# Optimization experiments

Measured on AMD Instinct MI355X. Metric: run time of the kernel, lower is better.

The kernel has to match this reference:

```python
"""Hybrid decoder trunk: two consecutive layers of an interleaved + parallel hybrid.

Even layers: macaron half-FFN -> [sliding-window GQA with sinks || chunked causal gMLP spatial gating]
(one combined input projection, head-group outputs concatenated into one output projection)
-> memory cross-attention -> macaron half-FFN.
Odd layers: macaron half-FFN -> causal multi-scale pooling mixer -> memory cross-attention -> macaron half-FFN.
Every sub-layer is sandwich-normalised: x <- x + w * RMSNorm_post(f(RMSNorm_pre(x))).

Inputs : x (BATCH, SEQ, D_MODEL) float32, mem (BATCH, 256, D_MODEL) float32, plus parameters.
Output : (BATCH, SEQ, D_MODEL).
"""
import jax, jax.numpy as jnp
from jax import lax

D_MODEL = 2048
BATCH = 4
SEQ = 4096
DEPTH = 2

MEM_LEN = 256
EPS = 1e-6
HEAD_DIM = 64
N_Q_HEADS = 16
N_KV_HEADS = 2
Q_PER_KV = N_Q_HEADS // N_KV_HEADS
ATTN_WIDTH = N_Q_HEADS * HEAD_DIM
KV_WIDTH = N_KV_HEADS * HEAD_DIM
WINDOW = 128
BLOCK = 128
ROPE_DIM = HEAD_DIM // 4
ROPE_THETA = 500000.0
SGU_GROUPS = 8
SGU_WIDTH = D_MODEL // 2
SGU_GROUP_DIM = SGU_WIDTH // SGU_GROUPS
CHUNK = 128
IN_WIDTH = ATTN_WIDTH + 2 * KV_WIDTH + 2 * SGU_WIDTH
MIX_WIDTH = ATTN_WIDTH + SGU_WIDTH
POOL_WINDOWS = (2, 4, 8, 16)
N_POOL_GROUPS = len(POOL_WINDOWS)
POOL_GROUP_DIM = D_MODEL // N_POOL_GROUPS
X_HEADS = 4
X_HEAD_DIM = 128
X_WIDTH = X_HEADS * X_HEAD_DIM
D_FF = 5632
N_NORMS = 8
N_EVEN = (DEPTH + 1) // 2
N_ODD = DEPTH // 2


def rms_norm(x, g):
    xf = x.astype(jnp.float32)
    y = xf * lax.rsqrt(jnp.mean(xf * xf, axis=-1, keepdims=True) + EPS)
    return (y * g.astype(jnp.float32)).astype(x.dtype)


def swiglu(h, wg, wu, wd):
    return (jax.nn.silu(h @ wg) * (h @ wu)) @ wd


def rope_tables(seq):
    half = ROPE_DIM // 2
    inv = ROPE_THETA ** (-jnp.arange(half, dtype=jnp.float32) * 2.0 / ROPE_DIM)
    ang = jnp.arange(seq, dtype=jnp.float32)[:, None] * inv[None, :]
    return jnp.cos(ang)[:, None, :], jnp.sin(ang)[:, None, :]


def partial_rope(x, cos, sin):
    xf = x.astype(jnp.float32)
    half = ROPE_DIM // 2
    x1 = xf[..., :half]
    x2 = xf[..., half:ROPE_DIM]
    rot = jnp.concatenate([x1 * cos - x2 * sin, x2 * cos + x1 * sin, xf[..., ROPE_DIM:]], axis=-1)
    return rot.astype(x.dtype)


def swa_sink_attention(q, k, v, sinks):
    b, s = q.shape[0], q.shape[1]
    nb = s // BLOCK
    qb = q.reshape(b, nb, BLOCK, N_KV_HEADS, Q_PER_KV, HEAD_DIM)
    pad = ((0, 0), (BLOCK, 0), (0, 0), (0, 0))
    kp = jnp.pad(k, pad).reshape(b, nb + 1, BLOCK, N_KV_HEADS, HEAD_DIM)
    vp = jnp.pad(v, pad).reshape(b, nb + 1, BLOCK, N_KV_HEADS, HEAD_DIM)
    kb = jnp.concatenate([kp[:, :-1], kp[:, 1:]], axis=2)
    vb = jnp.concatenate([vp[:, :-1], vp[:, 1:]], axis=2)
    scores = jnp.einsum('bnqhgd,bnkhd->bnhgqk', qb, kb,
                        preferred_element_type=jnp.float32) * (HEAD_DIM ** -0.5)
    qi = jnp.arange(BLOCK)[:, None]
    kj = jnp.arange(2 * BLOCK)[None, :]
    rel = qi + BLOCK - kj
    band = (rel >= 0) & (rel < WINDOW)
    not_pad = (jnp.arange(nb)[:, None, None] > 0) | (kj >= BLOCK)[None]
    valid = band[None] & not_pad
    scores = jnp.where(valid[None, :, None, None], scores, jnp.float32(-1e30))
    sink = jnp.broadcast_to(
        sinks.astype(jnp.float32).reshape(N_KV_HEADS, Q_PER_KV)[None, None, :, :, None, None],
        scores.shape[:-1] + (1,))
    probs = jax.nn.softmax(jnp.concatenate([scores, sink], axis=-1), axis=-1)[..., :-1]
    out = jnp.einsum('bnhgqk,bnkhd->bnqhgd', probs.astype(v.dtype), vb)
    return out.reshape(b, s, ATTN_WIDTH)


def chunked_spatial_gating(u, v, ln_g, ln_b, w_s, b_s):
    b, s = u.shape[0], u.shape[1]
    nc = s // CHUNK
    vf = v.astype(jnp.float32)
    mu = jnp.mean(vf, axis=-1, keepdims=True)
    var = jnp.mean(jnp.square(vf - mu), axis=-1, keepdims=True)
    vn = ((vf - mu) * lax.rsqrt(var + EPS) * ln_g.astype(jnp.float32) + ln_b.astype(jnp.float32)).astype(v.dtype)
    vc = vn.reshape(b, nc, CHUNK, SGU_GROUPS, SGU_GROUP_DIM)
    causal = jnp.tril(jnp.ones((CHUNK, CHUNK), dtype=w_s.dtype))
    mixed = jnp.einsum('gij,bnjgc->bnigc', w_s * causal[None], vc) \
        + jnp.transpose(b_s)[None, None, :, :, None]
    return u * mixed.reshape(b, s, SGU_WIDTH).astype(u.dtype)


def attn_sgu_mixer(h, w_in, w_out, sinks, ln_g, ln_b, w_s, b_s, cos, sin):
    b, s = h.shape[0], h.shape[1]
    z = h @ w_in
    o1 = ATTN_WIDTH
    o2 = o1 + KV_WIDTH
    o3 = o2 + KV_WIDTH
    o4 = o3 + SGU_WIDTH
    q = partial_rope(z[..., :o1].reshape(b, s, N_Q_HEADS, HEAD_DIM), cos, sin)
    k = partial_rope(z[..., o1:o2].reshape(b, s, N_KV_HEADS, HEAD_DIM), cos, sin)
    v = z[..., o2:o3].reshape(b, s, N_KV_HEADS, HEAD_DIM)
    attn = swa_sink_attention(q, k, v, sinks)
    gate = chunked_spatial_gating(jax.nn.gelu(z[..., o3:o4]), jax.nn.gelu(z[..., o4:]), ln_g, ln_b, w_s, b_s)
    return jnp.concatenate([attn, gate], axis=-1) @ w_out


def multiscale_pool_mixer(h, pool_w, pool_scale):
    b, s = h.shape[0], h.shape[1]
    hf = h.astype(jnp.float32).reshape(b, s, N_POOL_GROUPS, POOL_GROUP_DIM)
    cs = jnp.cumsum(hf, axis=1)
    count = jnp.arange(1, s + 1, dtype=jnp.float32)
    outs = []
    for gi, w in enumerate(POOL_WINDOWS):
        c = cs[:, :, gi]
        prev = jnp.pad(c, ((0, 0), (w, 0), (0, 0)))[:, :s]
        mean = (c - prev) / jnp.minimum(count, jnp.float32(w))[None, :, None]
        outs.append(mean - hf[:, :, gi])
    pooled = jnp.stack(outs, axis=2).astype(h.dtype)
    y = jnp.einsum('bsgc,gcd->bsgd', pooled, pool_w).reshape(b, s, D_MODEL)
    return y * pool_scale


def memory_cross_attention(h, mem_n, wq, wk, wv, wo):
    b, s = h.shape[0], h.shape[1]
    m = mem_n.shape[1]
    q = (h @ wq).reshape(b, s, X_HEADS, X_HEAD_DIM)
    k = (mem_n @ wk).reshape(b, m, X_HEADS, X_HEAD_DIM)
    v = (mem_n @ wv).reshape(b, m, X_HEADS, X_HEAD_DIM)
    sc = jnp.einsum('bshd,bmhd->bhsm', q, k, preferred_element_type=jnp.float32) * (X_HEAD_DIM ** -0.5)
    p = jax.nn.softmax(sc, axis=-1)
    o = jnp.einsum('bhsm,bmhd->bshd', p.astype(v.dtype), v).reshape(b, s, X_WIDTH)
    return o @ wo


def setup_inputs(seed: int = 0) -> dict:
    key = jax.random.key(seed)
    ks = jax.random.split(key, 24)
    f32 = jnp.float32

    def w(k, shape, fan_in):
        return jax.random.normal(k, shape, f32) * (fan_in ** -0.5)

    return {
        "x": jax.random.normal(ks[0], (BATCH, SEQ, D_MODEL), f32),
        "mem": jax.random.normal(ks[1], (BATCH, MEM_LEN, D_MODEL), f32),
        "norms": 1.0 + 0.1 * jax.random.normal(ks[2], (DEPTH, N_NORMS, D_MODEL), f32),
        "mem_norm": 1.0 + 0.1 * jax.random.normal(ks[3], (DEPTH, D_MODEL), f32),
        "ffn1_wg": w(ks[4], (DEPTH, D_MODEL, D_FF), D_MODEL),
        "ffn1_wu": w(ks[5], (DEPTH, D_MODEL, D_FF), D_MODEL),
        "ffn1_wd": w(ks[6], (DEPTH, D_FF, D_MODEL), D_FF),
        "ffn2_wg": w(ks[7], (DEPTH, D_MODEL, D_FF), D_MODEL),
        "ffn2_wu": w(ks[8], (DEPTH, D_MODEL, D_FF), D_MODEL),
        "ffn2_wd": w(ks[9], (DEPTH, D_FF, D_MODEL), D_FF),
        "x_wq": w(ks[10], (DEPTH, D_MODEL, X_WIDTH), D_MODEL),
        "x_wk": w(ks[11], (DEPTH, D_MODEL, X_WIDTH), D_MODEL),
        "x_wv": w(ks[12], (DEPTH, D_MODEL, X_WIDTH), D_MODEL),
        "x_wo": w(ks[13], (DEPTH, X_WIDTH, D_MODEL), X_WIDTH),
        "mix_w_in": w(ks[14], (N_EVEN, D_MODEL, IN_WIDTH), D_MODEL),
        "mix_w_out": w(ks[15], (N_EVEN, MIX_WIDTH, D_MODEL), MIX_WIDTH),
        "attn_sinks": 0.5 * jax.random.normal(ks[16], (N_EVEN, N_Q_HEADS), f32),
        "sgu_ln_g": 1.0 + 0.1 * jax.random.normal(ks[17], (N_EVEN, SGU_WIDTH), f32),
        "sgu_ln_b": 0.02 * jax.random.normal(ks[18], (N_EVEN, SGU_WIDTH), f32),
        "sgu_w": w(ks[19], (N_EVEN, SGU_GROUPS, CHUNK, CHUNK), CHUNK),
        "sgu_b": 1.0 + 0.1 * jax.random.normal(ks[20], (N_EVEN, SGU_GROUPS, CHUNK), f32),
        "pool_w": w(ks[21], (N_ODD, N_POOL_GROUPS, POOL_GROUP_DIM, POOL_GROUP_DIM), POOL_GROUP_DIM),
        "pool_scale": 1.0 + 0.2 * jax.random.normal(ks[22], (N_ODD, D_MODEL), f32),
    }


def reference(x, mem, norms, mem_norm, ffn1_wg, ffn1_wu, ffn1_wd, ffn2_wg, ffn2_wu, ffn2_wd,
              x_wq, x_wk, x_wv, x_wo, mix_w_in, mix_w_out, attn_sinks, sgu_ln_g, sgu_ln_b,
              sgu_w, sgu_b, pool_w, pool_scale):
    cos, sin = rope_tables(x.shape[1])
    for layer in range(DEPTH):
        g = norms[layer]
        h = rms_norm(x, g[0])
        x = x + 0.5 * rms_norm(swiglu(h, ffn1_wg[layer], ffn1_wu[layer], ffn1_wd[layer]), g[1])
        h = rms_norm(x, g[2])
        i = layer // 2
        if layer % 2 == 0:
            m = attn_sgu_mixer(h, mix_w_in[i], mix_w_out[i], attn_sinks[i], sgu_ln_g[i], sgu_ln_b[i],
                               sgu_w[i], sgu_b[i], cos, sin)
        else:
            m = multiscale_pool_mixer(h, pool_w[i], pool_scale[i])
        x = x + rms_norm(m, g[3])
        h = rms_norm(x, g[4])
        mem_n = rms_norm(mem, mem_norm[layer])
        x = x + rms_norm(memory_cross_attention(h, mem_n, x_wq[layer], x_wk[layer], x_wv[layer], x_wo[layer]), g[5])
        h = rms_norm(x, g[6])
        x = x + 0.5 * rms_norm(swiglu(h, ffn2_wg[layer], ffn2_wu[layer], ffn2_wd[layer]), g[7])
    return x
```

## Files before the change

kernel.hip:

```cpp
#include <hip/hip_runtime.h>
#include <hip/hip_cooperative_groups.h>
#include <cstdio>
#include <cstdint>
#include <cmath>
namespace cg = cooperative_groups;

#define LAS __attribute__((address_space(3)))
#define GAS __attribute__((address_space(1)))
typedef unsigned short bf16_t;
typedef short bf16x8 __attribute__((ext_vector_type(8)));
typedef short s16x4 __attribute__((ext_vector_type(4)));
typedef float f32x4 __attribute__((ext_vector_type(4)));
typedef float f32x2 __attribute__((ext_vector_type(2)));
typedef unsigned u32x4 __attribute__((ext_vector_type(4)));
typedef unsigned u32x2 __attribute__((ext_vector_type(2)));

constexpr int MTOK = 16384, DM = 2048, DFF = 5632, SEQ = 4096, MEMROWS = 1024;
constexpr int INW = 3328;
constexpr float EPS = 1e-6f;

constexpr size_t MiB = 1u << 20;
constexpr size_t WS_CNT  = 16384;
constexpr size_t WS_ROPE = 1 * MiB;
constexpr size_t WS_XB   = 2 * MiB;
// ... 257 lines not shown
                    xv[ai][m][bj] = *(const GAS u32x4*)((const GAS bf16_t*)XB + ((size_t)u.pm * BM + ai * HALF + wr * 64 + m * 16 + fr) * DM + col0 + bj * HALF);
        exchange_wait(u, wid, lane, 0, wgt);
#pragma unroll
        for (int ai = 0; ai < 2; ++ai)
#pragma unroll
            for (int bj = 0; bj < 2; ++bj)
                xv[ai][3][bj] = *(const GAS u32x4*)((const GAS bf16_t*)XB + ((size_t)u.pm * BM + ai * HALF + wr * 64 + 3 * 16 + fr) * DM + col0 + bj * HALF);
        f32x4 gp[2][2];
#pragma unroll
        for (int bj = 0; bj < 2; ++bj)
#pragma unroll
            for (int n = 0; n < 2; ++n) gp[bj][n] = *(const GAS f32x4*)((const GAS float*)g_post + col0 + bj * HALF + 4 * n);
#pragma unroll
        for (int ai = 0; ai < 2; ++ai)
#pragma unroll
            for (int m = 0; m < 4; ++m) {
                const int r = ai * HALF + wr * 64 + m * 16 + fr; const float sr = S[r];
                const size_t off = ((size_t)u.pm * BM + r) * DM + col0;
#pragma unroll
                for (int bj = 0; bj < 2; ++bj) {
                    const u32x4 xw = xv[ai][m][bj];
                    const f32x4 x0 = (f32x4){bflo(xw.x), bfhi(xw.x), bflo(xw.y), bfhi(xw.y)}, x1 = (f32x4){bflo(xw.z), bfhi(xw.z), bflo(xw.w), bfhi(xw.w)};
                    const f32x4 o0 = x0 + acc[ai][bj][m][0] * gp[bj][0] * sr, o1 = x1 + acc[ai][bj][m][1] * gp[bj][1] * sr;
                    acc[ai][bj][m][0] = o0; acc[ai][bj][m][1] = o1;
                    if (OUT) { *(GAS f32x4*)((GAS float*)OUT + off + bj * HALF) = o0; *(GAS f32x4*)((GAS float*)OUT + off + bj * HALF + 4) = o1; }
                    else { u32x4 w; w.x = cvt_pk_bf16(o0[0], o0[1]); w.y = cvt_pk_bf16(o0[2], o0[3]); w.z = cvt_pk_bf16(o1[0], o1[1]); w.w = cvt_pk_bf16(o1[2], o1[3]);
                           *(GAS u32x4*)((GAS bf16_t*)XB + off + bj * HALF) = w; }
                }
            }
        if (!OUT) publish(acc, u, wr, wc, fr, fq, wid, lane);
    }
};

template <class Epi, class Sched, bool HALFN = false>
__device__ __forceinline__ void gemm_phase(LAS unsigned char* lds, const Gemm g, const Sched& S, const Epi& E) {
    const int tid = fresh_tid(), wid = __builtin_amdgcn_readfirstlane(tid >> 6), lane = tid & 63, wr = wid >> 2, wc = wid & 3, fr = lane & 15, fq = lane >> 4;
    const int nt = g.K / BK;
    unsigned voffA[2], voffB[2];
#pragma unroll
    for (int i = 0; i < 2; ++i) { int R, C; stage_rc(tid * 16 + i * 8192, R, C); const int Rb = (R & ~31) + perm32(R & 31);
        voffA[i] = (unsigned)(R * g.lda + C) * 2u; voffB[i] = (unsigned)(Rb * g.ldb + C) * 2u; }
    const size_t kstep = (size_t)(BK * 2);
    const size_t hA = (size_t)HALF * g.lda * 2, hB = (size_t)HALF * g.ldb * 2, tA = 2 * hA, tB = HALFN ? hB : 2 * hB;
    const unsigned ldsw = (unsigned)wid * 1024u;
    const int aoff = lds_byte(wr * 64 + fr, fq * 8), boff = lds_byte(wc * 32 + fr, fq * 8);
#define PG8_SA(b, h) (((b) * 2 + (h)) * HTB)
#define PG8_SB(b, h) ((4 + (b) * 2 + (h)) * HTB)
#define PG8_STAGE(bufoff, gbase, voff) do { _Pragma("unroll") for (int _i = 0; _i < 2; ++_i) \
        __builtin_amdgcn_global_load_lds((const GAS unsigned*)((const GAS char*)(gbase) + (voff)[_i]), (LAS unsigned*)(lds + (bufoff) + ldsw + _i * 8192), 16, 0, 0); } while (0)
#define PG8_LDA(dst, b, h) do { _Pragma("unroll") for (int m = 0; m < 4; ++m) _Pragma("unroll") for (int k = 0; k < 2; ++k) dst[m][k] = *(const LAS bf16x8*)(lds + PG8_SA(b, h) + aoff + m * 2048 + k * 1024); } while (0)
#define PG8_LDB(dst, b, h) do { _Pragma("unroll") for (int n = 0; n < 2; ++n) _Pragma("unroll") for (int k = 0; k < 2; ++k) dst[n][k] = *(const LAS bf16x8*)(lds + PG8_SB(b, h) + boff + n * 2048 + k * 1024); } while (0)
#define PG8_MMA(ai, bj, At, Bt) do { __builtin_amdgcn_s_setprio(1); _Pragma("unroll") for (int m = 0; m < 4; ++m) _Pragma("unroll") for (int n = 0; n < 2; ++n) _Pragma("unroll") for (int k = 0; k < 2; ++k) \
        acc[ai][bj][m][n] = __builtin_amdgcn_mfma_f32_16x16x32_bf16(Bt[n][k], At[m][k], acc[ai][bj][m][n], 0, 0, 0); __builtin_amdgcn_s_setprio(0); } while (0)
#define PG8_WAIT_V(n) asm volatile("s_waitcnt vmcnt(" #n ")" ::: "memory")
#define PG8_WAIT_L(n) asm volatile("s_waitcnt lgkmcnt(" #n ")" ::: "memory")
#define PG8_BAR __builtin_amdgcn_s_barrier()
#define PG8_SCHED __builtin_amdgcn_sched_barrier(0)
    Unit cur, nxt; int ui = 0;
    if (!S.next(0, cur)) return;
    cur.ord = 0;
    f32x4 acc[2][2][4][2];
#pragma unroll
    for (int a = 0; a < 2; ++a)
#pragma unroll
        for (int b = 0; b < 2; ++b)
#pragma unroll
            for (int m = 0; m < 4; ++m)
#pragma unroll
                for (int n = 0; n < 2; ++n) acc[a][b][m][n] = (f32x4){0.f, 0.f, 0.f, 0.f};
    bf16x8 At[4][2], B0[2][2], B1[2][2];
    const GAS char* cA = (const GAS char*)g.A + (size_t)cur.pm * tA + (size_t)(cur.pn >> g.a_shift) * g.a_stride;
    const GAS char* cB = (const GAS char*)g.Bt + (size_t)cur.pn * tB;
    PG8_STAGE(PG8_SB(0, 0), cB, voffB); PG8_STAGE(PG8_SB(0, 1), cB + hB, voffB); PG8_STAGE(PG8_SA(0, 0), cA, voffA); PG8_STAGE(PG8_SA(0, 1), cA + hA, voffA);
    if (wr == 1) PG8_BAR;
    PG8_WAIT_V(2); PG8_BAR;
    PG8_STAGE(PG8_SB(1, 0), cB + kstep, voffB); PG8_STAGE(PG8_SA(1, 0), cA + kstep, voffA); PG8_STAGE(PG8_SB(1, 1), cB + hB + kstep, voffB);
    PG8_WAIT_V(6); PG8_BAR;
    for (;;) {
        const bool has_next = S.next(ui + 1, nxt); nxt.ord = ui + 1;
        const GAS char* nA = has_next ? (const GAS char*)g.A + (size_t)nxt.pm * tA + (size_t)(nxt.pn >> g.a_shift) * g.a_stride : cA;
        const GAS char* nB = has_next ? (const GAS char*)g.Bt + (size_t)nxt.pn * tB : cB;
        for (int t = 0; t < nt; t += 2) {
            const bool last = (t == nt - 2);
            const GAS char* a1 = cA + (size_t)(t + 1) * kstep;
            const GAS char* a2 = last ? nA : cA + (size_t)(t + 2) * kstep; const GAS char* b2 = last ? nB : cB + (size_t)(t + 2) * kstep;
            const GAS char* a3 = a2 + kstep; const GAS char* b3 = b2 + kstep;
            PG8_LDB(B0, 0, 0); if constexpr (!HALFN) PG8_LDB(B1, 0, 1); PG8_SCHED; PG8_LDA(At, 0, 0); PG8_STAGE(PG8_SA(1, 1), a1 + hA, voffA);
            PG8_WAIT_V(8); PG8_WAIT_L(0); PG8_BAR; PG8_MMA(0, 0, At, B0); if constexpr (!HALFN) PG8_MMA(0, 1, At, B1); PG8_BAR; PG8_SCHED;
            PG8_LDA(At, 0, 1); PG8_STAGE(PG8_SB(0, 0), b2, voffB); PG8_STAGE(PG8_SB(0, 1), b2 + hB, voffB); PG8_STAGE(PG8_SA(0, 0), a2, voffA);
            PG8_WAIT_V(8); PG8_WAIT_L(0); PG8_BAR; PG8_MMA(1, 0, At, B0); if constexpr (!HALFN) PG8_MMA(1, 1, At, B1); PG8_BAR; PG8_SCHED;
            PG8_LDB(B0, 1, 0); if constexpr (!HALFN) PG8_LDB(B1, 1, 1); PG8_SCHED; PG8_LDA(At, 1, 0); PG8_STAGE(PG8_SA(0, 1), a2 + hA, voffA);
            PG8_WAIT_V(8); PG8_WAIT_L(0); PG8_BAR; PG8_MMA(0, 0, At, B0); if constexpr (!HALFN) PG8_MMA(0, 1, At, B1); PG8_BAR; PG8_SCHED;
            PG8_LDA(At, 1, 1); PG8_STAGE(PG8_SB(1, 0), b3, voffB); PG8_STAGE(PG8_SB(1, 1), b3 + hB, voffB); PG8_STAGE(PG8_SA(1, 0), a3, voffA);
            PG8_WAIT_V(8); PG8_WAIT_L(0); PG8_BAR; PG8_MMA(1, 0, At, B0); if constexpr (!HALFN) PG8_MMA(1, 1, At, B1); PG8_BAR; PG8_SCHED;
        }
        if (wr == 0) PG8_BAR;
        E(acc, cur, wr, wc, fr, fq);
        if (!has_next) break;
#pragma unroll
        for (int a = 0; a < 2; ++a)
#pragma unroll
            for (int b = 0; b < 2; ++b)
#pragma unroll
                for (int m = 0; m < 4; ++m)
#pragma unroll
                    for (int n = 0; n < 2; ++n) acc[a][b][m][n] = (f32x4){0.f, 0.f, 0.f, 0.f};
// ... 101 lines not shown
            vva[c] = *(const GAS u32x4*)(zr + 1152 + kvh * 64 + ch * 8);
            x1a[c] = *(const GAS u32x4*)(zr + 1024 + kvh * 64); x2a[c] = *(const GAS u32x4*)(zr + 1024 + kvh * 64 + 8);
            const GAS f32x4* tp = (const GAS f32x4*)(rope + (size_t)(okp ? pos : 0) * 8);
#pragma unroll
            for (int p = 0; p < 4; ++p) tba[c][p] = tp[p];
        }
        asm volatile("" ::: "memory");
#pragma unroll
        for (int c = 0; c < 4; ++c) {
            const int idx = tid + 512 * c, key = idx >> 3, ch = idx & 7;
            const bool okp = (blk * 128 - 128 + key) >= 0;
            u32x4 r1, r2; rope_rot_t(x1a[c], x2a[c], tba[c], r1, r2);
            u32x4 kv = ch == 0 ? r1 : (ch == 1 ? r2 : kva[c]), vv = vva[c];
            if (!okp) { kv = (u32x4){0u, 0u, 0u, 0u}; vv = (u32x4){0u, 0u, 0u, 0u}; }
            *(LAS u32x4*)(Ks + key * SA_KLD + ch * 8) = kv;
#pragma unroll
            for (int p = 0; p < 4; ++p) { Vt[(ch * 8 + 2 * p) * SA_VLD + key] = (bf16_t)(vv[p] & 0xffffu); Vt[(ch * 8 + 2 * p + 1) * SA_VLD + key] = (bf16_t)(vv[p] >> 16); }
        }
    }
    for (int idx = tid; idx < 64 * 24; idx += 512) Vt[(idx / 24) * SA_VLD + 256 + (idx % 24)] = 0;
    __syncthreads();
    const int hq = kvh * 8 + wid; const float sink = ((const GAS float*)sinks)[hq];
    const int qi = lane & 15, g = lane >> 4;
    for (int qs = 0; qs < 8; ++qs) {
        const int row = tokq + 16 * qs + qi, pos = blk * 128 + 16 * qs + qi;
        const GAS bf16_t* zr = zg + (size_t)row * INW + hq * 64;
        bf16x8 qf0, qf1;
        { const u32x4 x1 = *(const GAS u32x4*)(zr), x2 = *(const GAS u32x4*)(zr + 8); u32x4 r1, r2; rope_rot(x1, x2, rope + (size_t)pos * 8, r1, r2);
          const u32x4 own = *(const GAS u32x4*)(zr + 8 * g);
          const u32x4 sel = g == 0 ? r1 : (g == 1 ? r2 : own); qf0 = __builtin_bit_cast(bf16x8, sel); }
        qf1 = __builtin_bit_cast(bf16x8, *(const GAS u32x4*)(zr + 32 + 8 * g));
        f32x4 s[9];
#pragma unroll
        for (int t3 = 0; t3 < 3; ++t3) {
            bf16x8 ka[3], kb[3];
#pragma unroll
            for (int i = 0; i < 3; ++i) { const LAS bf16_t* kp = Ks + (16 * (qs + 3 * t3 + i) + qi) * SA_KLD + 8 * g; ka[i] = *(const LAS bf16x8*)kp; kb[i] = *(const LAS bf16x8*)(kp + 32); }
            f32x4 acc[3];
#pragma unroll
            for (int i = 0; i < 3; ++i) acc[i] = MFMA16(ka[i], qf0, ((f32x4){0.f, 0.f, 0.f, 0.f}));
#pragma unroll
            for (int i = 0; i < 3; ++i) s[3 * t3 + i] = MFMA16(kb[i], qf1, acc[i]);
            __builtin_amdgcn_sched_barrier(0);
        }
        float mx = sink;
        const int i = 16 * qs + qi;
#pragma unroll
        for (int t = 0; t < 9; ++t)
#pragma unroll
            for (int r = 0; r < 4; ++r) {
                const int j = 16 * (qs + t) + 4 * g + r;
                const bool valid = (j > i) && (j <= i + 128) && (blk > 0 || j >= 128);
                const float v = valid ? s[t][r] * 0.125f : -1e30f; s[t][r] = v; mx = fmaxf(mx, v);
            }
        mx = fmaxf(mx, __shfl_xor(mx, 16)); mx = fmaxf(mx, __shfl_xor(mx, 32));
        float l = 0.f;
#pragma unroll
        for (int t = 0; t < 9; ++t)
#pragma unroll
            for (int r = 0; r < 4; ++r) { const float e = __expf(s[t][r] - mx); s[t][r] = e; l += e; }
        l += __shfl_xor(l, 16); l += __shfl_xor(l, 32); l += __expf(sink - mx);
        const float inv = 1.0f / l;
        bf16x8 pf[5];
#pragma unroll
        for (int s5 = 0; s5 < 5; ++s5) {
            u32x4 w; w.x = cvt_pk_bf16(s[2 * s5][0], s[2 * s5][1]); w.y = cvt_pk_bf16(s[2 * s5][2], s[2 * s5][3]);
            if (2 * s5 + 1 < 9) { w.z = cvt_pk_bf16(s[(2 * s5 + 1) % 9][0], s[(2 * s5 + 1) % 9][1]); w.w = cvt_pk_bf16(s[(2 * s5 + 1) % 9][2], s[(2 * s5 + 1) % 9][3]); } else { w.z = 0u; w.w = 0u; }
            pf[s5] = __builtin_bit_cast(bf16x8, w);
        }
        f32x4 ov[4];
#pragma unroll
        for (int dt = 0; dt < 4; ++dt) ov[dt] = (f32x4){0.f, 0.f, 0.f, 0.f};
#pragma unroll
        for (int s5 = 0; s5 < 5; ++s5) {
            bf16x8 vf[4];
#pragma unroll
            for (int dt = 0; dt < 4; ++dt) {
                const LAS bf16_t* vp = Vt + (16 * dt + qi) * SA_VLD + 16 * (qs + 2 * s5) + 4 * g;
                const s16x4 lo = *(const LAS s16x4*)vp, hi = *(const LAS s16x4*)(vp + 16);
                vf[dt] = __builtin_shufflevector(lo, hi, 0, 1, 2, 3, 4, 5, 6, 7);
            }
#pragma unroll
            for (int dt = 0; dt < 4; ++dt) ov[dt] = MFMA16(vf[dt], pf[s5], ov[dt]);
            __builtin_amdgcn_sched_barrier(0);
        }
#pragma unroll
        for (int dt = 0; dt < 4; ++dt) {
            u32x2 w; w.x = cvt_pk_bf16(ov[dt][0] * inv, ov[dt][1] * inv); w.y = cvt_pk_bf16(ov[dt][2] * inv, ov[dt][3] * inv);
            *(GAS u32x2*)((GAS bf16_t*)cat + (size_t)row * DM + hq * 64 + 16 * dt + 4 * g) = w;
        }
    }
    __syncthreads();
}

constexpr int SG_LD = 136;
__device__ __forceinline__ void sgu_unit(LAS unsigned char* lds, const bf16_t* z, bf16_t* cat, const f32x2* sst, const bf16_t* wsgu, const float* ln_g, const float* ln_b, const float* b_s,
                                         int unit, int tid, int wid, int lane) {
    const int grp = unit & 7, chunk = (unit >> 3) & 31, b = unit >> 8;
    const int tb = b * SEQ + chunk * 128;
    LAS bf16_t* Vt = (LAS bf16_t*)lds;
    LAS bf16_t* Wl = (LAS bf16_t*)(lds + 128 * SG_LD * 2);
    LAS float* mu = (LAS float*)(lds + 2 * 128 * SG_LD * 2); LAS float* rs = mu + 128;
    const GAS bf16_t* zg = (const GAS bf16_t*)z;
    if (tid < 128) {
        float s1 = 0.f, s2 = 0.f;
#pragma unroll
        for (int p = 0; p < 16; ++p) { const f32x2 v = ((const GAS f32x2*)sst)[(size_t)p * MTOK + tb + tid]; s1 += v.x; s2 += v.y; }
        const float m = s1 * (1.0f / 1024.0f); const float var = fmaxf(s2 * (1.0f / 1024.0f) - m * m, 0.f);
        mu[tid] = m; rs[tid] = rsqrtf(var + EPS);
    }
    __syncthreads();
    {
        const int ch = tid & 15;
        u32x4 vva[4], wwa[4];
#pragma unroll
        for (int c = 0; c < 4; ++c) {
            const int idx = tid + 512 * c, j = idx >> 4;
            vva[c] = *(const GAS u32x4*)(zg + (size_t)(tb + j) * INW + 2304 + grp * 128 + ch * 8);
            wwa[c] = *(const GAS u32x4*)((const GAS bf16_t*)wsgu + (size_t)grp * 16384 + j * 128 + ch * 8);
        }
        const GAS float* lg = (const GAS float*)ln_g + grp * 128 + ch * 8; const GAS float* lb = (const GAS float*)ln_b + grp * 128 + ch * 8;
        const f32x4 lg0 = *(const GAS f32x4*)lg, lg1 = *(const GAS f32x4*)(lg + 4), lb0 = *(const GAS f32x4*)lb, lb1 = *(const GAS f32x4*)(lb + 4);
        const float lgv[8] = {lg0[0], lg0[1], lg0[2], lg0[3], lg1[0], lg1[1], lg1[2], lg1[3]}, lbv[8] = {lb0[0], lb0[1], lb0[2], lb0[3], lb1[0], lb1[1], lb1[2], lb1[3]};
        asm volatile("" ::: "memory");
#pragma unroll
        for (int c = 0; c < 4; ++c) {
            const int idx = tid + 512 * c, j = idx >> 4;
            const float m = mu[j], r = rs[j];
#pragma unroll
            for (int p = 0; p < 4; ++p) {
                const float v0 = (bflo(vva[c][p]) - m) * r * lgv[2 * p] + lbv[2 * p], v1 = (bfhi(vva[c][p]) - m) * r * lgv[2 * p + 1] + lbv[2 * p + 1];
                const unsigned w = cvt_pk_bf16(v0, v1);
                Vt[(ch * 8 + 2 * p) * SG_LD + j] = (bf16_t)(w & 0xffffu); Vt[(ch * 8 + 2 * p + 1) * SG_LD + j] = (bf16_t)(w >> 16);
            }
            *(LAS u32x4*)(Wl + j * SG_LD + ch * 8) = wwa[c];
        }
    }
    __syncthreads();
    const int li = lane & 15, g = lane >> 4;
    u32x2 uuv[8]; float biasv[8];
#pragma unroll
    for (int it = 0; it < 8; ++it) {
        uuv[it] = *(const GAS u32x2*)(zg + (size_t)(tb + 16 * it + li) * INW + 1280 + grp * 128 + 16 * wid + 4 * g);
        biasv[it] = ((const GAS float*)b_s)[grp * 128 + 16 * it + li];
    }
    bf16x8 af[4];
#pragma unroll
    for (int ks = 0; ks < 4; ++ks) af[ks] = *(const LAS bf16x8*)(Vt + (16 * wid + li) * SG_LD + 32 * ks + 8 * g);
#pragma unroll
    for (int ip = 0; ip < 4; ++ip) {
        bf16x8 b0[4], b1[4];
#pragma unroll
        for (int ks = 0; ks < 4; ++ks) if (ks <= ip) {
            b0[ks] = *(const LAS bf16x8*)(Wl + (16 * (2 * ip) + li) * SG_LD + 32 * ks + 8 * g);
            b1[ks] = *(const LAS bf16x8*)(Wl + (16 * (2 * ip + 1) + li) * SG_LD + 32 * ks + 8 * g);
        }
        f32x4 acc2[2] = {(f32x4){0.f, 0.f, 0.f, 0.f}, (f32x4){0.f, 0.f, 0.f, 0.f}};
#pragma unroll
        for (int ks = 0; ks < 4; ++ks) if (ks <= ip) { acc2[0] = MFMA16(af[ks], b0[ks], acc2[0]); acc2[1] = MFMA16(af[ks], b1[ks], acc2[1]); }
#pragma unroll
        for (int h = 0; h < 2; ++h) {
            const int it = 2 * ip + h; const f32x4 acc = acc2[h];
            const int tok = tb + 16 * it + li; const int c0 = grp * 128 + 16 * wid + 4 * g;
            const float bias = biasv[it];
            const u32x2 uu = uuv[it];
            u32x2 w; w.x = cvt_pk_bf16(bflo(uu.x) * (acc[0] + bias), bfhi(uu.x) * (acc[1] + bias)); w.y = cvt_pk_bf16(bflo(uu.y) * (acc[2] + bias), bfhi(uu.y) * (acc[3] + bias));
            *(GAS u32x2*)((GAS bf16_t*)cat + (size_t)tok * DM + 1024 + c0) = w;
        }
    }
    __syncthreads();
}

constexpr int XA_KLD = 136, XA_VLD = 264;
__device__ __forceinline__ void xattn_unit(LAS unsigned char* lds, const bf16_t* q, const bf16_t* kv, bf16_t* o, int unit, int tid, int wid, int lane) {
    const int qb = unit & 15, head = (unit >> 4) & 3, b = unit >> 6;
    LAS bf16_t* Kc = (LAS bf16_t*)lds;
    LAS bf16_t* Vt = (LAS bf16_t*)(lds + 256 * XA_KLD * 2);
    const GAS bf16_t* kvg = (const GAS bf16_t*)kv;
    {
        u32x4 kka[8], vva[8];
#pragma unroll
        for (int c = 0; c < 8; ++c) {
            const int idx = tid + 512 * c, key = idx >> 4, ch = idx & 15;
            const GAS bf16_t* kr = kvg + (size_t)(b * 256 + key) * 1024 + head * 128 + ch * 8;
            kka[c] = *(const GAS u32x4*)kr; vva[c] = *(const GAS u32x4*)(kr + 512);
        }
        asm volatile("" ::: "memory");
#pragma unroll
        for (int c = 0; c < 8; ++c) {
            const int idx = tid + 512 * c, key = idx >> 4, ch = idx & 15;
            *(LAS u32x4*)(Kc + key * XA_KLD + ch * 8) = kka[c];
#pragma unroll
            for (int p = 0; p < 4; ++p) { Vt[(ch * 8 + 2 * p) * XA_VLD + key] = (bf16_t)(vva[c][p] & 0xffffu); Vt[(ch * 8 + 2 * p + 1) * XA_VLD + key] = (bf16_t)(vva[c][p] >> 16); }
        }
    }
    __syncthreads();
    const int qi = lane & 15, g = lane >> 4;
    for (int sb = 0; sb < 2; ++sb) {
        const int row = b * SEQ + qb * 256 + wid * 32 + sb * 16 + qi;
        const GAS bf16_t* qr = (const GAS bf16_t*)q + (size_t)row * 512 + head * 128 + 8 * g;
        bf16x8 qf[4];
#pragma unroll
        for (int ks = 0; ks < 4; ++ks) qf[ks] = __builtin_bit_cast(bf16x8, *(const GAS u32x4*)(qr + 32 * ks));
        f32x4 s[16];
#pragma unroll
        for (int k4 = 0; k4 < 4; ++k4) {
            bf16x8 kf[4][4];
#pragma unroll
            for (int i = 0; i < 4; ++i)
#pragma unroll
                for (int ks = 0; ks < 4; ++ks) kf[i][ks] = *(const LAS bf16x8*)(Kc + (16 * (4 * k4 + i) + qi) * XA_KLD + 32 * ks + 8 * g);
            f32x4 acc[4];
#pragma unroll
            for (int i = 0; i < 4; ++i) acc[i] = (f32x4){0.f, 0.f, 0.f, 0.f};
#pragma unroll
            for (int ks = 0; ks < 4; ++ks)
#pragma unroll
                for (int i = 0; i < 4; ++i) acc[i] = MFMA16(kf[i][ks], qf[ks], acc[i]);
#pragma unroll
            for (int i = 0; i < 4; ++i) s[4 * k4 + i] = acc[i] * 0.08838834764831845f;
            __builtin_amdgcn_sched_barrier(0);
        }
        float mx = -1e30f;
#pragma unroll
        for (int kt = 0; kt < 16; ++kt) mx = fmaxf(fmaxf(mx, fmaxf(s[kt][0], s[kt][1])), fmaxf(s[kt][2], s[kt][3]));
        mx = fmaxf(mx, __shfl_xor(mx, 16)); mx = fmaxf(mx, __shfl_xor(mx, 32));
        float l = 0.f;
#pragma unroll
        for (int kt = 0; kt < 16; ++kt)
#pragma unroll
            for (int r = 0; r < 4; ++r) { const float e = __expf(s[kt][r] - mx); s[kt][r] = e; l += e; }
        l += __shfl_xor(l, 16); l += __shfl_xor(l, 32);
        const float inv = 1.0f / l;
        bf16x8 pf[8];
#pragma unroll
        for (int s8 = 0; s8 < 8; ++s8) {
            u32x4 w; w.x = cvt_pk_bf16(s[2 * s8][0], s[2 * s8][1]); w.y = cvt_pk_bf16(s[2 * s8][2], s[2 * s8][3]);
            w.z = cvt_pk_bf16(s[2 * s8 + 1][0], s[2 * s8 + 1][1]); w.w = cvt_pk_bf16(s[2 * s8 + 1][2], s[2 * s8 + 1][3]);
            pf[s8] = __builtin_bit_cast(bf16x8, w);
        }
        f32x4 ov[8];
#pragma unroll
        for (int dt = 0; dt < 8; ++dt) ov[dt] = (f32x4){0.f, 0.f, 0.f, 0.f};
#pragma unroll
        for (int s8 = 0; s8 < 8; ++s8) {
            bf16x8 vf[8];
#pragma unroll
            for (int dt = 0; dt < 8; ++dt) {
                const LAS bf16_t* vp = Vt + (16 * dt + qi) * XA_VLD + 32 * s8 + 4 * g;
                const s16x4 lo = *(const LAS s16x4*)vp, hi = *(const LAS s16x4*)(vp + 16);
                vf[dt] = __builtin_shufflevector(lo, hi, 0, 1, 2, 3, 4, 5, 6, 7);
            }
#pragma unroll
            for (int dt = 0; dt < 8; ++dt) ov[dt] = MFMA16(vf[dt], pf[s8], ov[dt]);
            __builtin_amdgcn_sched_barrier(0);
        }
#pragma unroll
        for (int dt = 0; dt < 8; ++dt) {
            u32x2 w; w.x = cvt_pk_bf16(ov[dt][0] * inv, ov[dt][1] * inv); w.y = cvt_pk_bf16(ov[dt][2] * inv, ov[dt][3] * inv);
            *(GAS u32x2*)((GAS bf16_t*)o + (size_t)row * 512 + head * 128 + 16 * dt + 4 * g) = w;
        }
    }
    __syncthreads();
}

template <int W>
__device__ __forceinline__ void pool_body(const LAS float* R, const GAS bf16_t* hg, const f32x4 gv, GAS bf16_t* pg, int t0, int s0) {
    constexpr int NR = W - 1 + 32;
    u32x2 v[NR];
#pragma unroll
    for (int k = 0; k < NR; ++k) { const int tok = t0 - (W - 1) + k; v[k] = *(const GAS u32x2*)(hg + (size_t)(tok < 0 ? 0 : tok) * DM); }
    f32x4 sum = (f32x4){0.f, 0.f, 0.f, 0.f};
#pragma unroll
    for (int k = 0; k < W - 1; ++k) { const float r = R[16 - W + k]; sum += (f32x4){bflo(v[k].x), bfhi(v[k].x), bflo(v[k].y), bfhi(v[k].y)} * r; }
#pragma unroll
    for (int i = 0; i < 32; ++i) {
        const float r = R[15 + i];
        const f32x4 cur = (f32x4){bflo(v[W - 1 + i].x), bfhi(v[W - 1 + i].x), bflo(v[W - 1 + i].y), bfhi(v[W - 1 + i].y)} * r;
        const int cnt = (s0 + i + 1) < W ? (s0 + i + 1) : W;
        const float ic = 1.0f / (float)cnt;
        sum += cur;
        const f32x4 o = (sum * ic - cur) * gv;
        u32x2 wv; wv.x = cvt_pk_bf16(o[0], o[1]); wv.y = cvt_pk_bf16(o[2], o[3]);
        *(GAS u32x2*)(pg + (size_t)(t0 + i) * DM) = wv;
        const float ro = R[15 + i - (W - 1)];
        sum -= (f32x4){bflo(v[i].x), bfhi(v[i].x), bflo(v[i].y), bfhi(v[i].y)} * ro;
    }
}
__device__ __forceinline__ void pool_unit(LAS unsigned char* lds, const bf16_t* xb, const float* rs, const float* gpre, bf16_t* pooled, int unit, int tid) {
    LAS float* R = (LAS float*)lds;
    const int t0 = unit * 32, s0 = t0 & (SEQ - 1);
    if (tid < 47) { const int tok = t0 - 15 + tid; R[tid] = ((s0 - 15 + tid) >= 0) ? row_rs(rs, tok) : 0.f; }
    __syncthreads();
// ... 178 lines not shown

    if (gp >= lo && gp < hi) {
        prep_pass(a.in[0], Hb, RS, MTOK, gw, ngw, lane);
        conv_all(a, lds, wid, lane, gw, ngw);
        for (int idx = bx * 512 + tid; idx < SEQ * 8; idx += G * 512) {
            const int pos = idx >> 3, k = idx & 7;
            const float ang = (float)pos * a.inv[k];
            double rev = (double)ang * 0.15915494309189535; rev -= floor(rev);
            const float fr = (float)rev;
            ((GAS f32x2*)rope)[idx] = (f32x2){__builtin_amdgcn_cosf(fr), __builtin_amdgcn_sinf(fr)};
        }
        for (int idx = bx * 512 + tid; idx < MTOK * 8; idx += G * 512) ((GAS unsigned long long*)(ws + WS_XB))[idx] = 0ull;
        for (int idx = bx * 512 + tid; idx < 8 * 128 * 128; idx += G * 512) {
            const int i = (idx >> 7) & 127, j = idx & 127;
            const float v = (j <= i) ? ((const GAS float*)a.in[19])[idx] : 0.f;
            ((GAS bf16_t*)SGUW)[idx] = (bf16_t)(cvt_pk_bf16(v, 0.f) & 0xffffu);
        }
        SEAM();
    }
    ++gp;

#pragma unroll 1
    for (int layer = 0; layer < 2; ++layer) {
        const float* gl = norms + layer * 8 * DM;
        const unsigned char* wl = ws + WS_WL + (size_t)layer * WL_STRIDE;
#pragma unroll 1
        for (int p = 0; p < 10; ++p) {
            if ((layer == 1 && p == 3) || p == 6) continue;
            if (gp >= lo && gp < hi) {
                const int tid = fresh_tid(), lane = tid & 63, wid = __builtin_amdgcn_readfirstlane(tid >> 6);
                if (p == 0 || p == 8) {
                    pg8::Gemm g{Hb, (const bf16_t*)(wl + (p == 0 ? WO_W1A : WO_W2A)), MTOK, 2 * DFF, DM, DM, DM, 0, 0u};
                    pg8::StaticOrder S; S.init(MTOK, 2 * DFF, G, bx);
                    fill_rs_table((LAS float*)(lds + XL_OFF), RS, S, tid);
                    pg8::EpiSwiglu E{HID, RS, (const LAS float*)(lds + XL_OFF)};
                    pg8::gemm_phase<pg8::EpiSwiglu, pg8::StaticOrder>(lds, g, S, E);
                } else if (p == 1 || p == 9 || p == 4 || p == 7) {
                    pg8::Gemm g;
                    if (p == 1 || p == 9) g = pg8::Gemm{HID, (const bf16_t*)(wl + (p == 1 ? WO_W1D : WO_W2D)), MTOK, DM, DFF, DFF, DFF, 0, 0u};
                    else if (p == 7) g = pg8::Gemm{Ob, (const bf16_t*)(wl + WO_WO), MTOK, DM, 512, 512, 512, 0, 0u};
                    else if (layer == 0) g = pg8::Gemm{CAT, (const bf16_t*)(wl + WO_WOUT), MTOK, DM, DM, DM, DM, 0, 0u};
                    else g = pg8::Gemm{POOLB, (const bf16_t*)(wl + WO_WPOOL), MTOK, DM, 512, DM, 512, 1, 1024u};
                    const int gi = (p == 1) ? 1 : (p == 4) ? 3 : (p == 7) ? 5 : 7;
                    const int seq = layer * 4 + (gi >> 1);
                    const bool final_ = (p == 9 && layer == 1);
                    pg8::PanelOrder S; S.init(MTOK, G, bx);
                    pg8::EpiNorm E{Hb, final_ ? a.out : nullptr, RS, gl + gi * DM, (p == 1 || p == 9) ? 0.5f : 1.0f,
                                   (float*)(ws + WS_XB), (unsigned*)(ws + WS_CNT), (unsigned)(seq + 1), lds + XL_OFF};
                    pg8::gemm_phase<pg8::EpiNorm, pg8::PanelOrder>(lds, g, S, E);
                } else if (p == 2) {
                    if (layer == 0) {
                        pg8::Gemm g{Hb, (const bf16_t*)(wl + WO_WIN), MTOK, INW, DM, DM, DM, 0, 0u};
                        pg8::StaticOrder S; S.init(MTOK, INW, G, bx);
                        fill_rs_table((LAS float*)(lds + XL_OFF), RS, S, tid);
                        pg8::EpiAct E{Zb, INW, 5, 9, sst, RS, (const LAS float*)(lds + XL_OFF)};
                        for (int k = 0; k < 3; ++k) {
                            if (k > 0) {
                                const unsigned char* wk = ws + WS_WL + (size_t)(k - 1) * WL_STRIDE;
                                g = pg8::Gemm{(const bf16_t*)(ws + WS_MEMN + (size_t)(k - 1) * 4 * MiB), (const bf16_t*)(wk + WO_WKV), MEMROWS, 1024, DM, DM, DM, 0, 0u};
                                S.init(MEMROWS, 1024, G, G > 96 ? (bx + G - 64 - 16 * (k - 1)) % G : bx);
                                E = pg8::EpiAct{(bf16_t*)(ws + WS_KV + (size_t)(k - 1) * 2 * MiB), 1024, 1 << 30, 1 << 30, sst, nullptr, nullptr};
                            }
                            pg8::gemm_phase<pg8::EpiAct, pg8::StaticOrder>(lds, g, S, E);
                        }
                    } else {
                        for (int u = bx; u < MTOK / 32; u += G) pool_unit(lds, Hb, RS, gl + 2 * DM, POOLB, u, tid);
                    }
                } else if (p == 3) {
                    for (int u = bx; u < 256 + 1024; u += G) {
// ... 47 lines not shown
```

Baseline: 4.785 ms.

## Overlap RMS-scale table fill with GEMM prologue and restructure attention MFMA loops

The per-row RMS inverse-scale table for the SwiGLU up-projection GEMM is now built inside the GEMM prologue, after the first tile loads are issued. Its global loads for all of the block's units are batched up front, so the work hides behind the initial staging latency instead of running serially beforehand. Separately, the sliding-window attention, gMLP spatial gating and cross-attention inner loops are reordered so each output tile's MFMA chain finishes and is stored before the next begins. That reduces live accumulator and fragment registers, which could raise occupancy, but exposes more serial MFMA dependency chains.

Measured after the change: 4.760 ms. Within noise of the previous version (-0.5%).

```diff
diff --git a/kernel.hip b/kernel.hip
--- a/kernel.hip
+++ b/kernel.hip
@@ -313,8 +313,28 @@
     }
 };
 
-template <class Epi, class Sched, bool HALFN = false>
-__device__ __forceinline__ void gemm_phase(LAS unsigned char* lds, const Gemm g, const Sched& S, const Epi& E) {
+struct NoPre { __device__ __forceinline__ void operator()() const {} };
+template <class Sched>
+struct RsFill {
+    LAS float* T; const float* rsp; const Sched* S; int tid;
+    __device__ __forceinline__ void operator()() const {
+        const int half = __builtin_amdgcn_readfirstlane(tid >> 8), lt = tid & 255;
+        f32x4 a[8], b[8]; bool ok[8];
+#pragma unroll
+        for (int j = 0; j < 8; ++j) {
+            Unit u; const int i = 2 * j + half;
+            ok[j] = (i < 15) && S->next(i, u);
+            const int pm = ok[j] ? u.pm : 0;
+            const GAS float* p = (const GAS float*)rsp + ((size_t)pm * 256 + lt) * 8;
+            a[j] = *(const GAS f32x4*)p; b[j] = *(const GAS f32x4*)(p + 4);
+        }
+#pragma unroll
+        for (int j = 0; j < 8; ++j)
+            if (ok[j]) T[(2 * j + half) * 256 + lt] = __builtin_amdgcn_rsqf((((a[j][0] + a[j][1]) + (a[j][2] + a[j][3])) + ((b[j][0] + b[j][1]) + (b[j][2] + b[j][3]))) * (1.0f / DM) + EPS);
+    }
+};
+template <class Epi, class Sched, bool HALFN = false, class Pre = NoPre>
+__device__ __forceinline__ void gemm_phase(LAS unsigned char* lds, const Gemm g, const Sched& S, const Epi& E, const Pre& pre = Pre()) {
     const int tid = fresh_tid(), wid = __builtin_amdgcn_readfirstlane(tid >> 6), lane = tid & 63, wr = wid >> 2, wc = wid & 3, fr = lane & 15, fq = lane >> 4;
     const int nt = g.K / BK;
     unsigned voffA[2], voffB[2];
@@ -353,6 +373,7 @@
     const GAS char* cA = (const GAS char*)g.A + (size_t)cur.pm * tA + (size_t)(cur.pn >> g.a_shift) * g.a_stride;
     const GAS char* cB = (const GAS char*)g.Bt + (size_t)cur.pn * tB;
     PG8_STAGE(PG8_SB(0, 0), cB, voffB); PG8_STAGE(PG8_SB(0, 1), cB + hB, voffB); PG8_STAGE(PG8_SA(0, 0), cA, voffA); PG8_STAGE(PG8_SA(0, 1), cA + hA, voffA);
+    pre();
     if (wr == 1) PG8_BAR;
     PG8_WAIT_V(2); PG8_BAR;
     PG8_STAGE(PG8_SB(1, 0), cB + kstep, voffB); PG8_STAGE(PG8_SA(1, 0), cA + kstep, voffA); PG8_STAGE(PG8_SB(1, 1), cB + hB + kstep, voffB);
@@ -520,16 +541,12 @@
         qf1 = __builtin_bit_cast(bf16x8, *(const GAS u32x4*)(zr + 32 + 8 * g));
         f32x4 s[9];
 #pragma unroll
-        for (int t3 = 0; t3 < 3; ++t3) {
-            bf16x8 ka[3], kb[3];
-#pragma unroll
-            for (int i = 0; i < 3; ++i) { const LAS bf16_t* kp = Ks + (16 * (qs + 3 * t3 + i) + qi) * SA_KLD + 8 * g; ka[i] = *(const LAS bf16x8*)kp; kb[i] = *(const LAS bf16x8*)(kp + 32); }
-            f32x4 acc[3];
-#pragma unroll
-            for (int i = 0; i < 3; ++i) acc[i] = MFMA16(ka[i], qf0, ((f32x4){0.f, 0.f, 0.f, 0.f}));
-#pragma unroll
-            for (int i = 0; i < 3; ++i) s[3 * t3 + i] = MFMA16(kb[i], qf1, acc[i]);
-            __builtin_amdgcn_sched_barrier(0);
+        for (int t = 0; t < 9; ++t) {
+            const LAS bf16_t* kp = Ks + (16 * (qs + t) + qi) * SA_KLD + 8 * g;
+            const bf16x8 a0 = *(const LAS bf16x8*)kp, a1 = *(const LAS bf16x8*)(kp + 32);
+            f32x4 acc = (f32x4){0.f, 0.f, 0.f, 0.f};
+            acc = MFMA16(a0, qf0, acc); acc = MFMA16(a1, qf1, acc); s[t] = acc;
+            if ((t % 3) == 2) __builtin_amdgcn_sched_barrier(0);
         }
         float mx = sink;
         const int i = 16 * qs + qi;
@@ -556,26 +573,19 @@
             if (2 * s5 + 1 < 9) { w.z = cvt_pk_bf16(s[(2 * s5 + 1) % 9][0], s[(2 * s5 + 1) % 9][1]); w.w = cvt_pk_bf16(s[(2 * s5 + 1) % 9][2], s[(2 * s5 + 1) % 9][3]); } else { w.z = 0u; w.w = 0u; }
             pf[s5] = __builtin_bit_cast(bf16x8, w);
         }
-        f32x4 ov[4];
-#pragma unroll
-        for (int dt = 0; dt < 4; ++dt) ov[dt] = (f32x4){0.f, 0.f, 0.f, 0.f};
-#pragma unroll
-        for (int s5 = 0; s5 < 5; ++s5) {
-            bf16x8 vf[4];
-#pragma unroll
-            for (int dt = 0; dt < 4; ++dt) {
+#pragma unroll
+        for (int dt = 0; dt < 4; ++dt) {
+            f32x4 acc = (f32x4){0.f, 0.f, 0.f, 0.f};
+#pragma unroll
+            for (int s5 = 0; s5 < 5; ++s5) {
                 const LAS bf16_t* vp = Vt + (16 * dt + qi) * SA_VLD + 16 * (qs + 2 * s5) + 4 * g;
                 const s16x4 lo = *(const LAS s16x4*)vp, hi = *(const LAS s16x4*)(vp + 16);
-                vf[dt] = __builtin_shufflevector(lo, hi, 0, 1, 2, 3, 4, 5, 6, 7);
-            }
-#pragma unroll
-            for (int dt = 0; dt < 4; ++dt) ov[dt] = MFMA16(vf[dt], pf[s5], ov[dt]);
+                const bf16x8 a = __builtin_shufflevector(lo, hi, 0, 1, 2, 3, 4, 5, 6, 7);
+                acc = MFMA16(a, pf[s5], acc);
+            }
+            u32x2 w; w.x = cvt_pk_bf16(acc[0] * inv, acc[1] * inv); w.y = cvt_pk_bf16(acc[2] * inv, acc[3] * inv);
+            *(GAS u32x2*)((GAS bf16_t*)cat + (size_t)row * DM + hq * 64 + 16 * dt + 4 * g) = w;
             __builtin_amdgcn_sched_barrier(0);
-        }
-#pragma unroll
-        for (int dt = 0; dt < 4; ++dt) {
-            u32x2 w; w.x = cvt_pk_bf16(ov[dt][0] * inv, ov[dt][1] * inv); w.y = cvt_pk_bf16(ov[dt][2] * inv, ov[dt][3] * inv);
-            *(GAS u32x2*)((GAS bf16_t*)cat + (size_t)row * DM + hq * 64 + 16 * dt + 4 * g) = w;
         }
     }
     __syncthreads();
@@ -632,29 +642,22 @@
         uuv[it] = *(const GAS u32x2*)(zg + (size_t)(tb + 16 * it + li) * INW + 1280 + grp * 128 + 16 * wid + 4 * g);
         biasv[it] = ((const GAS float*)b_s)[grp * 128 + 16 * it + li];
     }
-    bf16x8 af[4];
-#pragma unroll
-    for (int ks = 0; ks < 4; ++ks) af[ks] = *(const LAS bf16x8*)(Vt + (16 * wid + li) * SG_LD + 32 * ks + 8 * g);
-#pragma unroll
-    for (int ip = 0; ip < 4; ++ip) {
-        bf16x8 b0[4], b1[4];
-#pragma unroll
-        for (int ks = 0; ks < 4; ++ks) if (ks <= ip) {
-            b0[ks] = *(const LAS bf16x8*)(Wl + (16 * (2 * ip) + li) * SG_LD + 32 * ks + 8 * g);
-            b1[ks] = *(const LAS bf16x8*)(Wl + (16 * (2 * ip + 1) + li) * SG_LD + 32 * ks + 8 * g);
-        }
-        f32x4 acc2[2] = {(f32x4){0.f, 0.f, 0.f, 0.f}, (f32x4){0.f, 0.f, 0.f, 0.f}};
-#pragma unroll
-        for (int ks = 0; ks < 4; ++ks) if (ks <= ip) { acc2[0] = MFMA16(af[ks], b0[ks], acc2[0]); acc2[1] = MFMA16(af[ks], b1[ks], acc2[1]); }
-#pragma unroll
-        for (int h = 0; h < 2; ++h) {
-            const int it = 2 * ip + h; const f32x4 acc = acc2[h];
-            const int tok = tb + 16 * it + li; const int c0 = grp * 128 + 16 * wid + 4 * g;
-            const float bias = biasv[it];
-            const u32x2 uu = uuv[it];
-            u32x2 w; w.x = cvt_pk_bf16(bflo(uu.x) * (acc[0] + bias), bfhi(uu.x) * (acc[1] + bias)); w.y = cvt_pk_bf16(bflo(uu.y) * (acc[2] + bias), bfhi(uu.y) * (acc[3] + bias));
-            *(GAS u32x2*)((GAS bf16_t*)cat + (size_t)tok * DM + 1024 + c0) = w;
-        }
+#pragma unroll
+    for (int it = 0; it < 8; ++it) {
+        f32x4 acc = (f32x4){0.f, 0.f, 0.f, 0.f};
+#pragma unroll
+        for (int ks = 0; ks < 4; ++ks) {
+            if (32 * ks <= 16 * it + 15) {
+                const bf16x8 a = *(const LAS bf16x8*)(Vt + (16 * wid + li) * SG_LD + 32 * ks + 8 * g);
+                const bf16x8 bb = *(const LAS bf16x8*)(Wl + (16 * it + li) * SG_LD + 32 * ks + 8 * g);
+                acc = MFMA16(a, bb, acc);
+            }
+        }
+        const int tok = tb + 16 * it + li; const int c0 = grp * 128 + 16 * wid + 4 * g;
+        const float bias = biasv[it];
+        const u32x2 uu = uuv[it];
+        u32x2 w; w.x = cvt_pk_bf16(bflo(uu.x) * (acc[0] + bias), bfhi(uu.x) * (acc[1] + bias)); w.y = cvt_pk_bf16(bflo(uu.y) * (acc[2] + bias), bfhi(uu.y) * (acc[3] + bias));
+        *(GAS u32x2*)((GAS bf16_t*)cat + (size_t)tok * DM + 1024 + c0) = w;
     }
     __syncthreads();
 }
@@ -692,22 +695,12 @@
         for (int ks = 0; ks < 4; ++ks) qf[ks] = __builtin_bit_cast(bf16x8, *(const GAS u32x4*)(qr + 32 * ks));
         f32x4 s[16];
 #pragma unroll
-        for (int k4 = 0; k4 < 4; ++k4) {
-            bf16x8 kf[4][4];
-#pragma unroll
-            for (int i = 0; i < 4; ++i)
-#pragma unroll
-                for (int ks = 0; ks < 4; ++ks) kf[i][ks] = *(const LAS bf16x8*)(Kc + (16 * (4 * k4 + i) + qi) * XA_KLD + 32 * ks + 8 * g);
-            f32x4 acc[4];
-#pragma unroll
-            for (int i = 0; i < 4; ++i) acc[i] = (f32x4){0.f, 0.f, 0.f, 0.f};
-#pragma unroll
-            for (int ks = 0; ks < 4; ++ks)
-#pragma unroll
-                for (int i = 0; i < 4; ++i) acc[i] = MFMA16(kf[i][ks], qf[ks], acc[i]);
-#pragma unroll
-            for (int i = 0; i < 4; ++i) s[4 * k4 + i] = acc[i] * 0.08838834764831845f;
-            __builtin_amdgcn_sched_barrier(0);
+        for (int kt = 0; kt < 16; ++kt) {
+            f32x4 acc = (f32x4){0.f, 0.f, 0.f, 0.f};
+#pragma unroll
+            for (int ks = 0; ks < 4; ++ks) { const bf16x8 a = *(const LAS bf16x8*)(Kc + (16 * kt + qi) * XA_KLD + 32 * ks + 8 * g); acc = MFMA16(a, qf[ks], acc); }
+            s[kt] = acc * 0.08838834764831845f;
+            if (kt & 1) __builtin_amdgcn_sched_barrier(0);
         }
         float mx = -1e30f;
 #pragma unroll
@@ -727,26 +720,19 @@
             w.z = cvt_pk_bf16(s[2 * s8 + 1][0], s[2 * s8 + 1][1]); w.w = cvt_pk_bf16(s[2 * s8 + 1][2], s[2 * s8 + 1][3]);
             pf[s8] = __builtin_bit_cast(bf16x8, w);
         }
-        f32x4 ov[8];
-#pragma unroll
-        for (int dt = 0; dt < 8; ++dt) ov[dt] = (f32x4){0.f, 0.f, 0.f, 0.f};
-#pragma unroll
-        for (int s8 = 0; s8 < 8; ++s8) {
-            bf16x8 vf[8];
-#pragma unroll
-            for (int dt = 0; dt < 8; ++dt) {
+#pragma unroll
+        for (int dt = 0; dt < 8; ++dt) {
+            f32x4 acc = (f32x4){0.f, 0.f, 0.f, 0.f};
+#pragma unroll
+            for (int s8 = 0; s8 < 8; ++s8) {
                 const LAS bf16_t* vp = Vt + (16 * dt + qi) * XA_VLD + 32 * s8 + 4 * g;
                 const s16x4 lo = *(const LAS s16x4*)vp, hi = *(const LAS s16x4*)(vp + 16);
-                vf[dt] = __builtin_shufflevector(lo, hi, 0, 1, 2, 3, 4, 5, 6, 7);
-            }
-#pragma unroll
-            for (int dt = 0; dt < 8; ++dt) ov[dt] = MFMA16(vf[dt], pf[s8], ov[dt]);
+                const bf16x8 a = __builtin_shufflevector(lo, hi, 0, 1, 2, 3, 4, 5, 6, 7);
+                acc = MFMA16(a, pf[s8], acc);
+            }
+            u32x2 w; w.x = cvt_pk_bf16(acc[0] * inv, acc[1] * inv); w.y = cvt_pk_bf16(acc[2] * inv, acc[3] * inv);
+            *(GAS u32x2*)((GAS bf16_t*)o + (size_t)row * 512 + head * 128 + 16 * dt + 4 * g) = w;
             __builtin_amdgcn_sched_barrier(0);
-        }
-#pragma unroll
-        for (int dt = 0; dt < 8; ++dt) {
-            u32x2 w; w.x = cvt_pk_bf16(ov[dt][0] * inv, ov[dt][1] * inv); w.y = cvt_pk_bf16(ov[dt][2] * inv, ov[dt][3] * inv);
-            *(GAS u32x2*)((GAS bf16_t*)o + (size_t)row * 512 + head * 128 + 16 * dt + 4 * g) = w;
         }
     }
     __syncthreads();
@@ -991,9 +977,9 @@
                 if (p == 0 || p == 8) {
                     pg8::Gemm g{Hb, (const bf16_t*)(wl + (p == 0 ? WO_W1A : WO_W2A)), MTOK, 2 * DFF, DM, DM, DM, 0, 0u};
                     pg8::StaticOrder S; S.init(MTOK, 2 * DFF, G, bx);
-                    fill_rs_table((LAS float*)(lds + XL_OFF), RS, S, tid);
+                    const pg8::RsFill<pg8::StaticOrder> F{(LAS float*)(lds + XL_OFF), RS, &S, tid};
                     pg8::EpiSwiglu E{HID, RS, (const LAS float*)(lds + XL_OFF)};
-                    pg8::gemm_phase<pg8::EpiSwiglu, pg8::StaticOrder>(lds, g, S, E);
+                    pg8::gemm_phase<pg8::EpiSwiglu, pg8::StaticOrder, false, pg8::RsFill<pg8::StaticOrder>>(lds, g, S, E, F);
                 } else if (p == 1 || p == 9 || p == 4 || p == 7) {
                     pg8::Gemm g;
                     if (p == 1 || p == 9) g = pg8::Gemm{HID, (const bf16_t*)(wl + (p == 1 ? WO_W1D : WO_W2D)), MTOK, DM, DFF, DFF, DFF, 0, 0u};
```
